# Optimization experiments

Hardware: AMD Instinct MI355X
Metric: run time of the kernel (lower is better)

Reference implementation:

```python
import jax
import jax.numpy as jnp
from jax import lax

D_MODEL = 2048
BATCH = 4
SEQ = 2048
DEPTH = 1

GRID_W = 64
CTX_LEN = 256
HGRN_HEADS = 8
HGRN_HEAD_DIM = 128
HGRN_WIDTH = HGRN_HEADS * HGRN_HEAD_DIM
HGRN_CHUNK = 64
NA_HEADS = 8
NA_HEAD_DIM = 128
NA_WIDTH = NA_HEADS * NA_HEAD_DIM
WIN_R = 8
WIN_C = 16
ROPE_THETA = 10000.0
FFN_HIDDEN = 5632
CONV_W = 3
N_MOD = 6
EPS = 1e-6
IN_COLS = 5 * HGRN_WIDTH + 3 * NA_WIDTH + 2 * D_MODEL


def rmsnorm(x, g):
    xf = x.astype(jnp.float32)
    y = xf * lax.rsqrt(jnp.mean(xf * xf, axis=-1, keepdims=True) + EPS)
    return (y * g.astype(jnp.float32)).astype(x.dtype)


def modulate(h, shift, scale):
    return h * (1.0 + scale) + shift


def split_heads(t, n_heads):
    return t.reshape(t.shape[:-1] + (n_heads, t.shape[-1] // n_heads))


def split_columns(p):
    sizes = (HGRN_WIDTH,) * 5 + (NA_WIDTH,) * 3 + (D_MODEL, D_MODEL)
    outs, off = [], 0
    for s in sizes:
        outs.append(p[..., off:off + s])
        off += s
    return outs


def hgrn2_chunk_scan(q, logf, k, v, s0):
    bsz, L, nh, d = q.shape
    nc = L // HGRN_CHUNK

    def to_chunks(t):
        return t.reshape(bsz, nc, HGRN_CHUNK, nh, d).transpose(1, 0, 3, 2, 4)

    causal = jnp.tril(jnp.ones((HGRN_CHUNK, HGRN_CHUNK), dtype=bool))[:, :, None]

    def step(S, inp):
        qc, gc, kc, vc = inp
        cum = jnp.cumsum(gc, axis=2)
        o_inter = jnp.einsum('bhtk,bhkv->bhtv', qc * jnp.exp(cum), S)
        diff = cum[:, :, :, None, :] - cum[:, :, None, :, :]
        decay = jnp.where(causal, jnp.exp(jnp.where(causal, diff, 0.0)), 0.0)
        scores = jnp.einsum('bhtk,bhsk,bhtsk->bhts', qc, kc, decay)
        o_intra = jnp.einsum('bhts,bhsv->bhtv', scores, vc)
        last = cum[:, :, -1:, :]
        S_new = jnp.exp(last[:, :, 0, :])[..., None] * S + jnp.einsum('bhsk,bhsv->bhkv', kc * jnp.exp(last - cum), vc)
        return S_new, o_inter + o_intra

    s_fin, o = lax.scan(step, s0, (to_chunks(q), to_chunks(logf), to_chunks(k), to_chunks(v)))
    return o.transpose(1, 0, 3, 2, 4).reshape(bsz, L, nh, d), s_fin


def hgrn2_prep(q, f_logit, i_val, lb):
    f = lb + (1.0 - lb) * jax.nn.sigmoid(f_logit.astype(jnp.float32))
    return (split_heads(q.astype(jnp.float32), HGRN_HEADS),
            split_heads(jnp.log(f), HGRN_HEADS),
            split_heads(1.0 - f, HGRN_HEADS),
            split_heads(i_val.astype(jnp.float32), HGRN_HEADS))


def hgrn2_direction(ctx_in, lat_in, lb, reverse):
    ctx_t = hgrn2_prep(ctx_in[0], ctx_in[1], ctx_in[2], lb)
    lat_t = hgrn2_prep(lat_in[0], lat_in[1], lat_in[2], lb)
    if reverse:
        ctx_t = tuple(jnp.flip(t, axis=1) for t in ctx_t)
        lat_t = tuple(jnp.flip(t, axis=1) for t in lat_t)
    bsz = lat_t[0].shape[0]
    s0 = jnp.zeros((bsz, HGRN_HEADS, HGRN_HEAD_DIM, HGRN_HEAD_DIM), jnp.float32)
    o_ctx, s_ctx = hgrn2_chunk_scan(ctx_t[0], ctx_t[1], ctx_t[2], ctx_t[3], s0)
    o_lat, _ = hgrn2_chunk_scan(lat_t[0], lat_t[1], lat_t[2], lat_t[3], s_ctx)
    if reverse:
        o_ctx = jnp.flip(o_ctx, axis=1)
        o_lat = jnp.flip(o_lat, axis=1)
    return o_lat, o_ctx


def hgrn2_readout(o, g, norm_g, dtype):
    on = o * lax.rsqrt(jnp.mean(o * o, axis=-1, keepdims=True) + EPS) * norm_g.astype(jnp.float32)
    y = on.reshape(o.shape[:2] + (HGRN_WIDTH,)) * jax.nn.silu(g.astype(jnp.float32))
    return y.astype(dtype)


def qk_norm(t, g):
    tf = t.astype(jnp.float32)
    return tf * lax.rsqrt(jnp.mean(tf * tf, axis=-1, keepdims=True) + EPS) * g.astype(jnp.float32)


def axial_rope(t):
    L, d = t.shape[1], t.shape[-1]
    pos = jnp.arange(L, dtype=jnp.int32)
    row = (pos // GRID_W).astype(jnp.float32)
    col = (pos % GRID_W).astype(jnp.float32)
    half = d // 2
    nf = half // 2
    inv = ROPE_THETA ** (-jnp.arange(nf, dtype=jnp.float32) / nf)

    def rot(u, p):
        ang = p[:, None] * inv[None, :]
        cos = jnp.cos(ang)[None, :, None, :]
        sin = jnp.sin(ang)[None, :, None, :]
        u1, u2 = u[..., :nf], u[..., nf:]
        return jnp.concatenate([u1 * cos - u2 * sin, u1 * sin + u2 * cos], axis=-1)

    return jnp.concatenate([rot(t[..., :half], row), rot(t[..., half:], col)], axis=-1)


def neighbourhood_attention(q, k, v, k_ctx, v_ctx, rel_bias):
    bsz, L, nh, d = q.shape
    rows = L // GRID_W
    kr = min(WIN_R, rows)
    scale = d ** -0.5
    r = jnp.arange(rows)
    w = jnp.arange(GRID_W)
    row_start = jnp.clip(r - WIN_R // 2, 0, rows - kr)
    row_idx = row_start[:, None] + jnp.arange(kr)[None, :]
    col_start = jnp.clip(w - WIN_C // 2, 0, GRID_W - WIN_C)
    col_in = (w[None, :] >= col_start[:, None]) & (w[None, :] < col_start[:, None] + WIN_C)
    qg = q.reshape(bsz, rows, GRID_W, nh, d)
    kg = k.reshape(bsz, rows, GRID_W, nh, d)[:, row_idx]
    vg = v.reshape(bsz, rows, GRID_W, nh, d)[:, row_idx]
    s_band = jnp.einsum('brchd,brjwhd->bhrcjw', qg, kg).astype(jnp.float32) * scale
    dr = row_idx - r[:, None]
    dc = jnp.clip(w[None, :] - w[:, None], -(WIN_C - 1), WIN_C - 1)
    bias = rel_bias[:, (dr + WIN_R - 1)[:, None, :, None], (dc + WIN_C - 1)[None, :, None, :]]
    s_band = jnp.where(col_in[:, None, :], s_band + bias.astype(jnp.float32)[None], -jnp.inf)
    s_ctx = jnp.einsum('brchd,bnhd->bhrcn', qg, k_ctx).astype(jnp.float32) * scale
    n_band = kr * GRID_W
    s = jnp.concatenate([s_band.reshape(bsz, nh, rows, GRID_W, n_band), s_ctx], axis=-1)
    p = jax.nn.softmax(s, axis=-1)
    p_band = p[..., :n_band].reshape(bsz, nh, rows, GRID_W, kr, GRID_W)
    p_ctx = p[..., n_band:]
    o = jnp.einsum('bhrcjw,brjwhd->brchd', p_band, vg) + jnp.einsum('bhrcn,bnhd->brchd', p_ctx, v_ctx)
    return o.reshape(bsz, L, nh * d)


def context_attention(q, k, v):
    bsz, n, nh, d = q.shape
    s = jnp.einsum('bnhd,bmhd->bhnm', q, k).astype(jnp.float32) * (d ** -0.5)
    p = jax.nn.softmax(s, axis=-1)
    return jnp.einsum('bhnm,bmhd->bnhd', p, v).reshape(bsz, n, nh * d)


def branch_merge(y_a, y_b, gate_a, gate_b, w_a, w_b, w_o):
    z = jax.nn.sigmoid(gate_a) * (y_a @ w_a) + jax.nn.sigmoid(gate_b) * (y_b @ w_b)
    return z @ w_o


def dwconv_centred(u, w, b):
    L = u.shape[1]
    up = jnp.pad(u, ((0, 0), (1, 1), (0, 0)))
    return up[:, 0:L] * w[0] + up[:, 1:L + 1] * w[1] + up[:, 2:L + 2] * w[2] + b


def conv_ffn(h, w1, w3, cw, cb, w2):
    u = dwconv_centred(h @ w1, cw, cb)
    return (jax.nn.silu(u) * (h @ w3)) @ w2


def setup_inputs(seed: int = 0) -> dict:
    key = jax.random.key(seed)
    ks = jax.random.split(key, 24)

    def nrm(k, shape, scale):
        return jax.random.normal(k, shape, jnp.float32) * scale

    return {
        'x': nrm(ks[0], (BATCH, SEQ, D_MODEL), 1.0),
        'c': nrm(ks[1], (BATCH, D_MODEL), 1.0),
        'ctx': nrm(ks[2], (BATCH, CTX_LEN, D_MODEL), 1.0),
        'c_ctx': nrm(ks[3], (D_MODEL,), 1.0),
        'ada_w': nrm(ks[4], (DEPTH, D_MODEL, N_MOD * D_MODEL), D_MODEL ** -0.5),
        'ada_b': nrm(ks[5], (DEPTH, N_MOD * D_MODEL), 0.01),
        'norm1_g': 1.0 + nrm(ks[6], (DEPTH, D_MODEL), 0.02),
        'norm2_g': 1.0 + nrm(ks[7], (DEPTH, D_MODEL), 0.02),
        'w_in': nrm(ks[8], (DEPTH, D_MODEL, IN_COLS), D_MODEL ** -0.5),
        'hgrn_lb_logits': nrm(ks[9], (2, DEPTH + 1, HGRN_WIDTH), 0.5),
        'hgrn_norm_g': 1.0 + nrm(ks[10], (DEPTH, HGRN_HEAD_DIM), 0.02),
        'na_q_norm_g': 1.0 + nrm(ks[11], (DEPTH, NA_HEAD_DIM), 0.02),
        'na_k_norm_g': 1.0 + nrm(ks[12], (DEPTH, NA_HEAD_DIM), 0.02),
        'na_rel_bias': nrm(ks[13], (DEPTH, NA_HEADS, 2 * WIN_R - 1, 2 * WIN_C - 1), 0.1),
        'w_branch_a': nrm(ks[14], (DEPTH, HGRN_WIDTH, D_MODEL), HGRN_WIDTH ** -0.5),
        'w_branch_b': nrm(ks[15], (DEPTH, NA_WIDTH, D_MODEL), NA_WIDTH ** -0.5),
        'w_out': nrm(ks[16], (DEPTH, D_MODEL, D_MODEL), D_MODEL ** -0.5),
        'ffn_w1': nrm(ks[17], (DEPTH, D_MODEL, FFN_HIDDEN), D_MODEL ** -0.5),
        'ffn_w3': nrm(ks[18], (DEPTH, D_MODEL, FFN_HIDDEN), D_MODEL ** -0.5),
        'ffn_conv_w': nrm(ks[19], (DEPTH, CONV_W, FFN_HIDDEN), CONV_W ** -0.5),
        'ffn_conv_b': nrm(ks[20], (DEPTH, FFN_HIDDEN), 0.01),
        'ffn_w2': nrm(ks[21], (DEPTH, FFN_HIDDEN, D_MODEL), FFN_HIDDEN ** -0.5),
    }


def reference(x, c, ctx, c_ctx, ada_w, ada_b, norm1_g, norm2_g, w_in, hgrn_lb_logits, hgrn_norm_g,
              na_q_norm_g, na_k_norm_g, na_rel_bias, w_branch_a, w_branch_b, w_out,
              ffn_w1, ffn_w3, ffn_conv_w, ffn_conv_b, ffn_w2):
    lower_bounds = jnp.cumsum(jax.nn.softmax(hgrn_lb_logits.astype(jnp.float32), axis=1), axis=1)
    xc = ctx
    for l in range(DEPTH):
        last_layer = l == DEPTH - 1
        mod_l = jax.nn.silu(c) @ ada_w[l] + ada_b[l]
        mod_c = jax.nn.silu(c_ctx) @ ada_w[l] + ada_b[l]
        sh1, sc1, g1, sh2, sc2, g2 = [m[:, None, :] for m in jnp.split(mod_l, N_MOD, axis=-1)]
        sh1c, sc1c, g1c, sh2c, sc2c, g2c = jnp.split(mod_c, N_MOD, axis=-1)

        h = modulate(rmsnorm(x, norm1_g[l]), sh1, sc1)
        hc = modulate(rmsnorm(xc, norm1_g[l]), sh1c, sc1c)
        qa, fwa, fba, ia, ga, qn, kn, vn, gta, gtb = split_columns(h @ w_in[l])
        qa_c, fwa_c, fba_c, ia_c, ga_c, qn_c, kn_c, vn_c, gta_c, gtb_c = split_columns(hc @ w_in[l])

        o_lf, o_cf = hgrn2_direction((qa_c, fwa_c, ia_c), (qa, fwa, ia), lower_bounds[0, l], False)
        o_lb, o_cb = hgrn2_direction((qa_c, fba_c, ia_c), (qa, fba, ia), lower_bounds[1, l], True)
        y_a = hgrn2_readout(o_lf + o_lb, ga, hgrn_norm_g[l], x.dtype)

        q_n = axial_rope(qk_norm(split_heads(qn, NA_HEADS), na_q_norm_g[l]))
        k_n = axial_rope(qk_norm(split_heads(kn, NA_HEADS), na_k_norm_g[l]))
        v_n = split_heads(vn, NA_HEADS)
        k_c = qk_norm(split_heads(kn_c, NA_HEADS), na_k_norm_g[l])
        v_c = split_heads(vn_c, NA_HEADS)
        y_b = neighbourhood_attention(q_n, k_n, v_n, k_c, v_c, na_rel_bias[l]).astype(x.dtype)

        x_mid = x + g1 * branch_merge(y_a, y_b, gta, gtb, w_branch_a[l], w_branch_b[l], w_out[l])

        h2 = modulate(rmsnorm(x_mid, norm2_g[l]), sh2, sc2)
        x_new = x_mid + g2 * conv_ffn(h2, ffn_w1[l], ffn_w3[l], ffn_conv_w[l], ffn_conv_b[l], ffn_w2[l])

        if not last_layer:
            y_a_c = hgrn2_readout(o_cf + o_cb, ga_c, hgrn_norm_g[l], x.dtype)
            q_c = qk_norm(split_heads(qn_c, NA_HEADS), na_q_norm_g[l])
# ... rest of the reference not shown
```

## Files before the change

### kernel.hip

```cpp
#include <hip/hip_runtime.h>
#include <cstdio>
#include <cstdint>
#include <cmath>

__device__ __forceinline__ int lane_id() { int l; asm volatile("v_mbcnt_lo_u32_b32 %0, -1, 0\n\tv_mbcnt_hi_u32_b32 %0, -1, %0" : "=v"(l)); return l; }
__device__ __forceinline__ int tid_of(int wave_id) { int t = wave_id * 64 + lane_id(); asm volatile("" : "+v"(t)); return t; }
namespace pg8 {
#define PG8_LAS __attribute__((address_space(3)))
typedef unsigned short bf16_t;
typedef short bf16x8 __attribute__((ext_vector_type(8)));
typedef float f32x4 __attribute__((ext_vector_type(4)));
typedef unsigned u32x4 __attribute__((ext_vector_type(4)));
constexpr int BM = 256, BK = 64, HALF = 128, HTB = HALF * BK * 2  , STAGE_BYTES = 8 * HTB, NXCD = 8, WGM = 8;

__host__ __device__ __forceinline__ int lds_byte(int r, int c) { const int st = (r >> 4) * 2 + (c >> 5), rr = r & 15, cc = c & 31, ob = rr * 64 + cc * 2; return st * 1024 + (ob ^ (((ob >> 9) & 1) << 5)); }
__host__ __device__ __forceinline__ void stage_rc(int b, int& R, int& C) { const int st = b / 1024, sb = b % 1024, swz = sb ^ (((sb >> 9) & 1) << 5); R = (st >> 1) * 16 + swz / 64; C = (st & 1) * 32 + (swz % 64) / 2; }
__host__ __device__ __forceinline__ int perm32(int rho) { const int n = rho >> 4, i = rho & 15; return 8 * (i >> 2) + 4 * n + (i & 3); }

struct Unit { int pm, pn, br; };
struct Gemm { const bf16_t* A; const bf16_t* Bt; int M, N, K; };

struct StaticOrder {
    int nM, nN, nwg, G, c;
    __host__ __device__ void init(int M, int N, int G_, int c_) { nM = M / BM; nN = N / BM; nwg = nM * nN; G = G_; c = c_; }
// ... 160 lines not shown
    return v;
}
__device__ __forceinline__ float wave_max(float v) {
#pragma unroll
    for (int o = 1; o < 64; o <<= 1) v = fmaxf(v, __shfl_xor(v, o));
    return v;
}

constexpr size_t al256(size_t x) { return (x + 255) & ~(size_t)255; }
constexpr size_t WS_CTL   = 0;
constexpr size_t CTL_ZERO_BYTES = 1u << 20;
constexpr size_t WS_ROWSQ = 64 * 1024;
constexpr size_t WS_BIAS2 = WS_ROWSQ + (size_t)ML * 4;
static_assert(WS_BIAS2 + (size_t)4 * 2 * FFN * 4 <= CTL_ZERO_BYTES, "ctl");
constexpr size_t WS_MOD   = CTL_ZERO_BYTES;
constexpr size_t WS_LB    = al256(WS_MOD + (size_t)5 * IN_COLS * 4);
constexpr size_t WS_ROPE  = al256(WS_LB + 2 * WA * 4);
constexpr size_t WS_SMALL_END = al256(WS_ROPE + 2 * 64 * 32 * 4);
constexpr size_t WS_W13T  = al256(WS_SMALL_END);
constexpr size_t WS_W2T   = WS_W13T + (size_t)2 * FFN * D_MODEL * 2;
constexpr size_t WS_WAT   = WS_W2T + (size_t)D_MODEL * FFN * 2;
constexpr size_t WS_WBT   = WS_WAT + (size_t)D_MODEL * WA * 2;
constexpr size_t WS_WOT   = WS_WBT + (size_t)D_MODEL * WA * 2;
constexpr size_t WS_A_END = WS_WOT + (size_t)D_MODEL * D_MODEL * 2;
constexpr size_t SEGB = (size_t)MT * WA * 2;
constexpr size_t WS_QA  = WS_A_END;
constexpr size_t WS_FW  = WS_QA + SEGB;
constexpr size_t WS_FB  = WS_FW + 2 * SEGB;
constexpr size_t WS_IA  = WS_FB + 2 * SEGB;
constexpr size_t WS_GA  = WS_IA + SEGB;
constexpr size_t WS_QN  = WS_GA + (size_t)ML * WA * 2;
constexpr size_t WS_KN  = WS_QN + (size_t)ML * WA * 2;
constexpr size_t WS_VN  = WS_KN + SEGB;
constexpr size_t WS_GTA = WS_VN + SEGB;
constexpr size_t WS_GTB = WS_GTA + (size_t)ML * D_MODEL * 2;
constexpr size_t WS_D_END = WS_GTB + (size_t)ML * D_MODEL * 2;
constexpr size_t WS_WINT = WS_D_END;
constexpr size_t WS_OF   = WS_WINT;
constexpr size_t WS_OB   = WS_OF + (size_t)ML * WA * 2;
constexpr size_t WS_B_END = WS_WINT + (size_t)IN_COLS * D_MODEL * 2;
static_assert(WS_OB + (size_t)ML * WA * 2 <= WS_B_END, "B");
constexpr size_t WS_H   = WS_B_END;
constexpr size_t WS_YA  = WS_H;
constexpr size_t WS_YB  = WS_YA + (size_t)ML * WA * 2;
constexpr size_t WS_C_END = WS_H + (size_t)MT * D_MODEL * 2;
constexpr size_t WS_ACT_END = WS_D_END + (size_t)ML * FFN * 2;
constexpr size_t WS_HIMG = WS_WINT;
constexpr size_t WS_HIMG_END = WS_HIMG + (size_t)64 * 36 * 41472;
constexpr size_t WS_T1 = WS_WINT;
constexpr size_t WS_END0 = WS_C_END > WS_ACT_END ? WS_C_END : WS_ACT_END;
constexpr size_t WS_END = WS_END0 > WS_HIMG_END ? WS_END0 : WS_HIMG_END;
static_assert(WS_END <= 445000000, "ws budget");
constexpr size_t WS_Z   = WS_QA;
constexpr size_t WS_XMG = WS_GTB;
constexpr size_t WS_HALO = WS_QA;
static_assert(WS_HALO + (size_t)32 * 6 * FFN * 4 <= WS_XMG, "HALO overlay");
constexpr size_t WS_ACT = WS_WINT;
static_assert(WS_ACT + (size_t)ML * FFN * 2 <= WS_END, "ACT overlay");

struct Params {
    const float *x, *c, *ctx, *c_ctx, *ada_w, *ada_b, *norm1_g, *norm2_g, *w_in, *lb_logits, *hgrn_norm_g, *q_norm_g, *k_norm_g, *rel_bias,
                *w_a, *w_b, *w_o, *w1, *w3, *conv_w, *conv_b, *w2;
    float* out;
    unsigned char* ws;
    int wave_id, pad;
};

template <bool QKPERM, bool BIAS>
__device__ __forceinline__ void transpose_item(const float* W, int K, int N, bf16* WT, int row_off, LAS float* scr, int item, int lane, const float* sh2 = nullptr, float* bias2 = nullptr) {
    const int nblk = N / 32, kb = item / nblk, nb = item % nblk, k0 = 64 * kb, n0 = 32 * nb;
    if (BIAS) row_off += (n0 >> 7) * 128;
    float wv[32];
#pragma unroll
    for (int i = 0; i < 32; ++i) wv[i] = __builtin_nontemporal_load(W + (size_t)(k0 + 2 * i + (lane >> 5)) * N + n0 + (lane & 31));
#pragma unroll
    for (int i = 0; i < 32; ++i) scr[(2 * i + (lane >> 5)) * 33 + (lane & 31)] = wv[i];
    if (BIAS) {
        float a0 = 0.f, a1 = 0.f, a2 = 0.f, a3 = 0.f;
#pragma unroll
        for (int i = 0; i < 32; ++i) { const int k = k0 + 2 * i + (lane >> 5); const float w = wv[i];
            a0 += w * sh2[0 * IN_COLS + k]; a1 += w * sh2[1 * IN_COLS + k]; a2 += w * sh2[2 * IN_COLS + k]; a3 += w * sh2[3 * IN_COLS + k]; }
        a0 += __shfl_xor(a0, 32); a1 += __shfl_xor(a1, 32); a2 += __shfl_xor(a2, 32); a3 += __shfl_xor(a3, 32);
        if (lane < 32) { float* bp = bias2 + row_off + n0 + lane; atomicAdd(bp, a0); atomicAdd(bp + 2 * FFN, a1); atomicAdd(bp + 4 * FFN, a2); atomicAdd(bp + 6 * FFN, a3); }
    }
    asm volatile("s_waitcnt lgkmcnt(0)" ::: "memory");
    const int c = lane & 7;
#pragma unroll
    for (int j = 0; j < 4; ++j) { const int n = (lane >> 3) + 8 * j; const LAS float* s = scr + (8 * c) * 33 + n;
        u32x4 o; o.x = pk2(s[0 * 33], s[1 * 33]); o.y = pk2(s[2 * 33], s[3 * 33]); o.z = pk2(s[4 * 33], s[5 * 33]); o.w = pk2(s[6 * 33], s[7 * 33]);
        int cdst = n0 + n;
        if (QKPERM && cdst >= 5 * WA && cdst < 7 * WA) cdst = (cdst & ~0x30) | ((cdst & 0x10) << 1) | ((cdst & 0x20) >> 1);
        *(u32x4*)(WT + (size_t)(row_off + cdst) * K + k0 + 8 * c) = o; }
    asm volatile("s_waitcnt lgkmcnt(0)" ::: "memory");
}
__device__ __forceinline__ void phase_wconv_in(const Params& p, LAS unsigned char* lds, int gw, int NGW) {
    const int lane = lane_id(), wave = p.wave_id;
    LAS float* scr = (LAS float*)(lds + wave * 16384);
    constexpr int I_IN = (D_MODEL / 64) * (IN_COLS / 32);
    for (int it = gw; it < I_IN; it += NGW) transpose_item<true, false>(p.w_in, D_MODEL, IN_COLS, (bf16*)(p.ws + WS_WINT), 0, scr, it, lane);
}
__device__ __forceinline__ void phase_wconv_rest(const Params& p, LAS unsigned char* lds, int gw, int NGW) {
    const int lane = lane_id(), wave = p.wave_id;
    LAS float* scr = (LAS float*)(lds + 16384 + wave * 16384);
    constexpr int I_A = (WA / 64) * (D_MODEL / 32), I_O = (D_MODEL / 64) * (D_MODEL / 32), I_1 = (D_MODEL / 64) * (FFN / 32), I_2 = (FFN / 64) * (D_MODEL / 32);
    constexpr int NITEMS = 2 * I_A + I_O + 2 * I_1 + I_2;
    unsigned char* ws = p.ws;
// ... 54 lines not shown
        const float* sh = mod + (size_t)mr * IN_COLS, *scl = sh + D_MODEL;
        f32x4 v[8]; float s = 0.f;
#pragma unroll
        for (int j = 0; j < 8; ++j) { v[j] = *(const f32x4*)(xr + 4 * lane + 256 * j); s += (v[j].x * v[j].x + v[j].y * v[j].y) + (v[j].z * v[j].z + v[j].w * v[j].w); }
        const float rstd = __builtin_amdgcn_rsqf(wave_sum(s) * (1.0f / D_MODEL) + EPS);
#pragma unroll
        for (int j = 0; j < 8; ++j) { const int k = 4 * lane + 256 * j;
            const f32x4 g = *(const f32x4*)(p.norm1_g + k), a = *(const f32x4*)(scl + k), b = *(const f32x4*)(sh + k);
            const f32x4 h = v[j] * rstd * g * (a + 1.0f) + b;
            u32x2 o; o.x = pk2(h.x, h.y); o.y = pk2(h.z, h.w);
            *(u32x2*)(H + (size_t)m * D_MODEL + k) = o; }
    }
}

#define EPI_LOOP_BEGIN \
    _Pragma("unroll") for (int ai = 0; ai < 2; ++ai) _Pragma("unroll") for (int m = 0; m < 4; ++m) { const int row = u.pm * 256 + ai * 128 + wr * 64 + m * 16 + fr; \
    _Pragma("unroll") for (int bj = 0; bj < 2; ++bj) _Pragma("unroll") for (int n = 0; n < 2; ++n) { const int col = u.pn * 256 + bj * 128 + wc * 32 + n * 16 + fq * 4; const f32x4 v = acc[ai][bj][m][n];
#define EPI_LOOP_END } }

struct EpiInProj {
    static constexpr bool PERM = false, AFTER_DRAIN = false;
    unsigned char* ws; LAS unsigned char* lds; const float* qg; const float* kg;
    __device__ __forceinline__ void operator()(const f32x4 (&acc)[2][2][4][2], const pg8::Unit& u, int wr, int wc, int fr, int fq) const {
        { const int l_ = lane_id(); fr = l_ & 15; fq = l_ >> 4; }
        const int seg = u.pn >> 2;
        const bool ctxrow = u.pm >= ML / 256;
        const float* lb = (const float*)(ws + WS_LB);
        if (seg == 1 || seg == 2) {
            float* F = (float*)(ws + (seg == 1 ? WS_FW : WS_FB)); const float* lbd = lb + (seg - 1) * WA;
            f32x4 lbv[2][2];
#pragma unroll
            for (int bj = 0; bj < 2; ++bj)
#pragma unroll
                for (int n = 0; n < 2; ++n) lbv[bj][n] = *(const f32x4*)(lbd + u.pn * 256 + bj * 128 + wc * 32 + n * 16 + fq * 4 - seg * WA);
            EPI_LOOP_BEGIN
                const int c = col - seg * WA; const f32x4 l = lbv[bj][n]; f32x4 o;
                o.x = __logf(l.x + (1.0f - l.x) * sigmoidf_(v.x)); o.y = __logf(l.y + (1.0f - l.y) * sigmoidf_(v.y));
                o.z = __logf(l.z + (1.0f - l.z) * sigmoidf_(v.z)); o.w = __logf(l.w + (1.0f - l.w) * sigmoidf_(v.w));
                *(f32x4*)(F + (size_t)row * WA + c) = o;
            EPI_LOOP_END
        } else if (seg == 7) {
            bf16* VT = (bf16*)(ws + WS_VN);
            EPI_LOOP_BEGIN
                const int c = col - 7 * WA; const int hh = c >> 7, d = c & 127;
                int bb, tok; if (row < ML) { bb = row / SEQ; tok = row % SEQ; } else { bb = (row - ML) / CTX; tok = SEQ + (row - ML) % CTX; }
                bf16* o = VT + ((size_t)(bb * NHEAD + hh) * HD + d) * VT_PITCH + tok;
                o[0] = (bf16)f2bf(v.x); o[VT_PITCH] = (bf16)f2bf(v.y); o[2 * VT_PITCH] = (bf16)f2bf(v.z); o[3 * VT_PITCH] = (bf16)f2bf(v.w);
            EPI_LOOP_END
        } else if (seg == 5 || seg == 6) {
            if (ctxrow && seg == 5) return;
            LAS float* ssq = (LAS float*)(lds + 131072);
            const float* gn = (seg == 5) ? qg : kg; const float* rt = (const float*)(ws + WS_ROPE);
            bf16* O = (bf16*)(ws + (seg == 5 ? WS_QN : WS_KN));
#pragma unroll
            for (int ai = 0; ai < 2; ++ai)
#pragma unroll
                for (int m = 0; m < 4; ++m)
#pragma unroll
                    for (int bj = 0; bj < 2; ++bj) { const f32x4 a = acc[ai][bj][m][0], b = acc[ai][bj][m][1];
                        float sq = (a.x * a.x + a.y * a.y) + (a.z * a.z + a.w * a.w) + (b.x * b.x + b.y * b.y) + (b.z * b.z + b.w * b.w);
                        sq += __shfl_xor(sq, 16); sq += __shfl_xor(sq, 32);
                        if (fq == 0) ssq[((ai * 128 + wr * 64 + m * 16 + fr) * 2 + bj) * 4 + wc] = sq; }
            asm volatile("s_waitcnt lgkmcnt(0)" ::: "memory"); __builtin_amdgcn_s_barrier(); asm volatile("" ::: "memory");
            const int H = wc >> 1, jj = 16 * (wc & 1) + 4 * fq;
            const f32x4 g0 = *(const f32x4*)(gn + 64 * H + jj), g1 = *(const f32x4*)(gn + 64 * H + 32 + jj);
#pragma unroll
            for (int ai = 0; ai < 2; ++ai)
#pragma unroll
                for (int m = 0; m < 4; ++m) { const int rl = ai * 128 + wr * 64 + m * 16 + fr; const int row = u.pm * 256 + rl;
                    f32x4 cs = (f32x4){1.f, 1.f, 1.f, 1.f}, sn = (f32x4){0.f, 0.f, 0.f, 0.f};
                    if (!ctxrow) { const int t = row & (SEQ - 1); const int pos = (H == 0) ? (t >> 6) : (t & 63); cs = *(const f32x4*)(rt + pos * 32 + jj); sn = *(const f32x4*)(rt + 2048 + pos * 32 + jj); }
#pragma unroll
                    for (int bj = 0; bj < 2; ++bj) { const f32x4 s4 = *(const LAS f32x4*)(ssq + (rl * 2 + bj) * 4);
                        const float rstd = __builtin_amdgcn_rsqf(((s4.x + s4.y) + (s4.z + s4.w)) * (1.0f / HD) + EPS);
                        const f32x4 u1 = acc[ai][bj][m][0] * rstd * g0, u2 = acc[ai][bj][m][1] * rstd * g1;
                        const f32x4 o1 = u1 * cs - u2 * sn, o2 = u1 * sn + u2 * cs;
                        bf16* op = O + (size_t)row * WA + (u.pn & 3) * 256 + bj * 128 + wc * 32 + fq * 4;
                        u32x2 w1; w1.x = pk2(o1.x, o1.y); w1.y = pk2(o1.z, o1.w); *(u32x2*)op = w1;
                        u32x2 w2; w2.x = pk2(o2.x, o2.y); w2.y = pk2(o2.z, o2.w); *(u32x2*)(op + 16) = w2; }
                    asm volatile("" ::: "memory"); }
            asm volatile("s_waitcnt lgkmcnt(0)" ::: "memory"); __builtin_amdgcn_s_barrier(); asm volatile("" ::: "memory");
        } else if (seg == 0 || seg == 3) {
            if (ctxrow && seg == 0) return;
            bf16* O = (bf16*)(ws + (seg == 0 ? WS_QA : WS_IA));
            EPI_LOOP_BEGIN
                const int c = col - seg * WA; u32x2 o; o.x = pk2(v.x, v.y); o.y = pk2(v.z, v.w);
                *(u32x2*)(O + (size_t)row * WA + c) = o;
            EPI_LOOP_END
        } else if (seg == 4) {
            if (ctxrow) return;
            bf16* O = (bf16*)(ws + WS_GA);
            EPI_LOOP_BEGIN
                const int c = col - seg * WA; u32x2 o; o.x = pk2(siluf_(v.x), siluf_(v.y)); o.y = pk2(siluf_(v.z), siluf_(v.w));
                *(u32x2*)(O + (size_t)row * WA + c) = o;
            EPI_LOOP_END
        } else {
            if (ctxrow) return;
            const bool isa = seg < 10;
            bf16* O = (bf16*)(ws + (isa ? WS_GTA : WS_GTB)); const int cbase = isa ? 8 * WA : 10 * WA;
            EPI_LOOP_BEGIN
                const int c = col - cbase; u32x2 o; o.x = pk2(sigmoidf_(v.x), sigmoidf_(v.y)); o.y = pk2(sigmoidf_(v.z), sigmoidf_(v.w));
                *(u32x2*)(O + (size_t)row * D_MODEL + c) = o;
            EPI_LOOP_END
        }
    }
};

constexpr int CTX_UNITS = (MC / 256) * 20;
struct InProjOrder : pg8::StaticOrder {
    __device__ bool next(int i, pg8::Unit& u) const {
        if (pg8::StaticOrder::next(i, u)) return true;
        const long L = (long)i * G + c - nwg; if (L < 0 || L >= CTX_UNITS) return false;
        const int t = (int)L, j = t % 20; u.pm = ML / 256 + t / 20; u.pn = (j < 12) ? 4 + j : 12 + j; u.br = 0; return true; }
};
struct MergeOrder : pg8::StaticOrder {
    const bf16* A1; const bf16* B1;
    __device__ bool next(int i, pg8::Unit& u) const { if (!pg8::StaticOrder::next(i >> 1, u)) return false; u.br = i & 1; return true; }
    __device__ __forceinline__ const char* a_base(const pg8::Gemm& g, const pg8::Unit& u, size_t tstep) const { return (const char*)(u.br ? A1 : g.A) + (size_t)u.pm * tstep; }
    __device__ __forceinline__ const char* b_base(const pg8::Gemm& g, const pg8::Unit& u, size_t tstep) const { return (const char*)(u.br ? B1 : g.Bt) + (size_t)u.pn * tstep; }
};
#define EPI_BATCH_BEGIN _Pragma("unroll") for (int ai = 0; ai < 2; ++ai) _Pragma("unroll") for (int mh = 0; mh < 4; mh += 2) {
#define EPI_BATCH_END }
#define EPI_VEC_LOOP _Pragma("unroll") for (int m2 = 0; m2 < 2; ++m2) _Pragma("unroll") for (int bj = 0; bj < 2; ++bj) _Pragma("unroll") for (int n = 0; n < 2; ++n)
#define EPI_VEC_IDX const int m = mh + m2, vi = (m2 * 2 + bj) * 2 + n; const int row = u.pm * 256 + ai * 128 + wr * 64 + m * 16 + fr, col = u.pn * 256 + bj * 128 + wc * 32 + n * 16 + fq * 4; (void)vi
#define EPI_WVEC_LOOP _Pragma("unroll") for (int m2 = 0; m2 < 2; ++m2) _Pragma("unroll") for (int bj = 0; bj < 2; ++bj)
#define EPI_WVEC_IDX const int m = mh + m2, wi = m2 * 2 + bj; const int row = u.pm * 256 + ai * 128 + wr * 64 + m * 16 + fr, col = u.pn * 256 + bj * 128 + wc * 32 + fq * 8; const unsigned off = (unsigned)(row * D_MODEL + col); (void)wi; (void)off
#define EPI_PIPE_IDX(b_) const int ai = (b_) >> 1, mh = 2 * ((b_) & 1); (void)ai; (void)mh
struct EpiMerge {
    static constexpr bool PERM = true, AFTER_DRAIN = false;
    unsigned char* ws; bf16* tmp;
    __device__ __forceinline__ void operator()(const f32x4 (&acc)[2][2][4][2], const pg8::Unit& u, int wr, int wc, int fr, int fq) const {
        { const int l_ = lane_id(); fr = l_ & 15; fq = l_ >> 4; }
        if (u.br == 0) {
            const bf16* G = (const bf16*)(ws + WS_GTA);
            u32x4 gv[4][4];
#pragma unroll
            for (int b = 0; b < 4; ++b) { EPI_PIPE_IDX(b); EPI_WVEC_LOOP { EPI_WVEC_IDX; gv[b][wi] = *(const u32x4*)(G + off); } }
#pragma unroll
            for (int b = 0; b < 4; ++b) { EPI_PIPE_IDX(b); EPI_WVEC_LOOP { EPI_WVEC_IDX; const u32x4 g = gv[b][wi]; const f32x4 v0 = acc[ai][bj][m][0], v1 = acc[ai][bj][m][1];
                    u32x4 o; o.x = pk2(bflo(g.x) * v0.x, bfhi(g.x) * v0.y); o.y = pk2(bflo(g.y) * v0.z, bfhi(g.y) * v0.w);
                    o.z = pk2(bflo(g.z) * v1.x, bfhi(g.z) * v1.y); o.w = pk2(bflo(g.w) * v1.z, bfhi(g.w) * v1.w);
                    *(u32x4*)(tmp + off) = o; } }
        } else {
            const bf16* G = (const bf16*)(ws + WS_GTB); bf16* Z = (bf16*)(ws + WS_Z);
            u32x4 gv[2][4], tv[2][4];
            { EPI_PIPE_IDX(0); EPI_WVEC_LOOP { EPI_WVEC_IDX; gv[0][wi] = *(const u32x4*)(G + off); tv[0][wi] = *(const u32x4*)(tmp + off); } }
#pragma unroll
            for (int b = 0; b < 4; ++b) {
                if (b < 3) { EPI_PIPE_IDX(b + 1); EPI_WVEC_LOOP { EPI_WVEC_IDX; gv[(b + 1) & 1][wi] = *(const u32x4*)(G + off); tv[(b + 1) & 1][wi] = *(const u32x4*)(tmp + off); } }
                { EPI_PIPE_IDX(b); EPI_WVEC_LOOP { EPI_WVEC_IDX; const u32x4 g = gv[b & 1][wi], t = tv[b & 1][wi]; const f32x4 v0 = acc[ai][bj][m][0], v1 = acc[ai][bj][m][1];
                    u32x4 o; o.x = pk2(bflo(t.x) + bflo(g.x) * v0.x, bfhi(t.x) + bfhi(g.x) * v0.y); o.y = pk2(bflo(t.y) + bflo(g.y) * v0.z, bfhi(t.y) + bfhi(g.y) * v0.w);
                    o.z = pk2(bflo(t.z) + bflo(g.z) * v1.x, bfhi(t.z) + bfhi(g.z) * v1.y); o.w = pk2(bflo(t.w) + bflo(g.w) * v1.z, bfhi(t.w) + bfhi(g.w) * v1.w);
                    *(u32x4*)(Z + off) = o; } }
            }
        }
    }
};
struct EpiOutProj {
    static constexpr bool PERM = true, AFTER_DRAIN = false;
    unsigned char* ws; const float* x; const float* norm2_g; float* out;
    __device__ __forceinline__ void operator()(const f32x4 (&acc)[2][2][4][2], const pg8::Unit& u, int wr, int wc, int fr, int fq) const {
        { const int l_ = lane_id(); fr = l_ & 15; fq = l_ >> 4; }
        const float* mod = (const float*)(ws + WS_MOD); bf16* XMG = (bf16*)(ws + WS_XMG); float* rowsq = (float*)(ws + WS_ROWSQ);
        const int bb = (u.pm * 256) / SEQ;
        const float* g1 = mod + (size_t)bb * IN_COLS + 2 * D_MODEL, *sc2 = mod + (size_t)bb * IN_COLS + 4 * D_MODEL;
        float ss[2][4];
#pragma unroll
        for (int ai = 0; ai < 2; ++ai)
#pragma unroll
            for (int m = 0; m < 4; ++m) ss[ai][m] = 0.f;
#pragma unroll
        for (int bj = 0; bj < 2; ++bj) {
            const int col = u.pn * 256 + bj * 128 + wc * 32 + fq * 8;
            const f32x4 cg0 = *(const f32x4*)(g1 + col), cg1 = *(const f32x4*)(g1 + col + 4), ch0 = *(const f32x4*)(sc2 + col), ch1 = *(const f32x4*)(sc2 + col + 4);
            f32x4 xv[2][4][2];
#pragma unroll
            for (int ai = 0; ai < 2; ++ai)
#pragma unroll
                for (int m = 0; m < 4; ++m) { const unsigned off = (unsigned)((u.pm * 256 + ai * 128 + wr * 64 + m * 16 + fr) * D_MODEL + col); xv[ai][m][0] = *(const f32x4*)((const char*)x + off * 4u); xv[ai][m][1] = *(const f32x4*)((const char*)x + off * 4u + 16); }
#pragma unroll
            for (int ai = 0; ai < 2; ++ai)
#pragma unroll
                for (int m = 0; m < 4; ++m) { const unsigned off = (unsigned)((u.pm * 256 + ai * 128 + wr * 64 + m * 16 + fr) * D_MODEL + col);
                    const f32x4 xm0 = xv[ai][m][0] + cg0 * acc[ai][bj][m][0], xm1 = xv[ai][m][1] + cg1 * acc[ai][bj][m][1];
                    *(f32x4*)((char*)out + off * 4u) = xm0; *(f32x4*)((char*)out + off * 4u + 16) = xm1;
                    ss[ai][m] += ((xm0.x * xm0.x + xm0.y * xm0.y) + (xm0.z * xm0.z + xm0.w * xm0.w)) + ((xm1.x * xm1.x + xm1.y * xm1.y) + (xm1.z * xm1.z + xm1.w * xm1.w));
                    const f32x4 h0 = xm0 * ch0, h1 = xm1 * ch1;
                    u32x4 o; o.x = pk2(h0.x, h0.y); o.y = pk2(h0.z, h0.w); o.z = pk2(h1.x, h1.y); o.w = pk2(h1.z, h1.w);
                    *(u32x4*)((char*)XMG + off * 2u) = o; }
        }
#pragma unroll
        for (int ai = 0; ai < 2; ++ai)
#pragma unroll
            for (int m = 0; m < 4; ++m) { float t = ss[ai][m]; t += __shfl_xor(t, 16); t += __shfl_xor(t, 32);
                if (fq == 0) atomicAdd(rowsq + u.pm * 256 + ai * 128 + wr * 64 + m * 16 + fr, t); }
    }
};
__device__ __forceinline__ float dpp_ror1(float v) { return __builtin_bit_cast(float, __builtin_amdgcn_update_dpp(0, __builtin_bit_cast(int, v), 0x121, 0xf, 0xf, false)); }
__device__ __forceinline__ float dpp_rol1(float v) { return __builtin_bit_cast(float, __builtin_amdgcn_update_dpp(0, __builtin_bit_cast(int, v), 0x12f, 0xf, 0xf, false)); }
__device__ __forceinline__ f32x4 ror1_4(const f32x4 v) { return (f32x4){dpp_ror1(v.x), dpp_ror1(v.y), dpp_ror1(v.z), dpp_ror1(v.w)}; }
__device__ __forceinline__ f32x4 rol1_4(const f32x4 v) { return (f32x4){dpp_rol1(v.x), dpp_rol1(v.y), dpp_rol1(v.z), dpp_rol1(v.w)}; }
struct EpiFfnUp {
    static constexpr bool PERM = true, AFTER_DRAIN = false;
    unsigned char* ws; LAS unsigned char* lds; const float* cw; const float* cb;
    __device__ __forceinline__ void operator()(const f32x4 (&acc_c)[2][2][4][2], const pg8::Unit& u, int wr, int wc, int fr, int fq) const {
        f32x4 (&acc)[2][2][4][2] = const_cast<f32x4 (&)[2][2][4][2]>(acc_c);
        { const int l_ = lane_id(); fr = l_ & 15; fq = l_ >> 4; }
        const float* rowsq = (const float*)(ws + WS_ROWSQ); bf16* ACT = (bf16*)(ws + WS_ACT); float* HALO = (float*)(ws + WS_HALO) + (size_t)u.pm * 6 * FFN;
        const int b = (u.pm * 256) / SEQ; const float* bias2 = (const float*)(ws + WS_BIAS2) + (size_t)b * 2 * FFN + u.pn * 256;
        const int cl = wc * 32 + fq * 8, ch0 = u.pn * 128 + cl;
        LAS float* X = (LAS float*)(lds + 131072);
#pragma unroll
        for (int ai = 0; ai < 2; ++ai)
#pragma unroll
            for (int m = 0; m < 4; ++m) { const int row = u.pm * 256 + ai * 128 + wr * 64 + m * 16 + fr;
                const float rstd = __builtin_amdgcn_rsqf(rowsq[row] * (1.0f / D_MODEL) + EPS);
#pragma unroll
                for (int bj = 0; bj < 2; ++bj)
#pragma unroll
                    for (int n = 0; n < 2; ++n) acc[ai][bj][m][n] = acc[ai][bj][m][n] * rstd + *(const f32x4*)(bias2 + bj * 128 + cl + 4 * n); }
#pragma unroll
        for (int ai = 0; ai < 2; ++ai) { const int bi = 2 * ai + wr;
            if (fr == 0) {
#pragma unroll
                for (int n = 0; n < 2; ++n) *(LAS f32x4*)(X + (bi * 2 + 0) * 128 + cl + 4 * n) = acc[ai][0][0][n]; }
            if (fr == 15) {
#pragma unroll
                for (int n = 0; n < 2; ++n) *(LAS f32x4*)(X + (bi * 2 + 1) * 128 + cl + 4 * n) = acc[ai][0][3][n]; } }
        asm volatile("s_waitcnt lgkmcnt(0)" ::: "memory"); __builtin_amdgcn_s_barrier(); asm volatile("" ::: "memory");
        if (wr == 0 && fr < 2) {
#pragma unroll
            for (int n = 0; n < 2; ++n) { *(f32x4*)(HALO + (size_t)fr * FFN + ch0 + 4 * n) = acc[0][0][0][n]; if (fr == 0) *(f32x4*)(HALO + (size_t)4 * FFN + ch0 + 4 * n) = acc[0][1][0][n]; } }
        if (wr == 1 && fr >= 14) {
#pragma unroll
            for (int n = 0; n < 2; ++n) { *(f32x4*)(HALO + (size_t)(fr - 12) * FFN + ch0 + 4 * n) = acc[1][0][3][n]; if (fr == 15) *(f32x4*)(HALO + (size_t)5 * FFN + ch0 + 4 * n) = acc[1][1][3][n]; } }
        f32x4 w0[2], w1[2], w2[2], cbv[2];
#pragma unroll
        for (int n = 0; n < 2; ++n) { w0[n] = *(const f32x4*)(cw + ch0 + 4 * n); w1[n] = *(const f32x4*)(cw + FFN + ch0 + 4 * n); w2[n] = *(const f32x4*)(cw + 2 * FFN + ch0 + 4 * n); cbv[n] = *(const f32x4*)(cb + ch0 + 4 * n); }
#pragma unroll
        for (int ai = 0; ai < 2; ++ai) { const int bi = 2 * ai + wr;
#pragma unroll
            for (int m = 0; m < 4; ++m) { u32x4 o;
#pragma unroll
                for (int n = 0; n < 2; ++n) { const f32x4 cur = acc[ai][0][m][n];
                    f32x4 pu, nd;
                    if (m > 0) pu = ror1_4(acc[ai][0][m > 0 ? m - 1 : 0][n]); else pu = (bi > 0) ? *(const LAS f32x4*)(X + ((bi - 1) * 2 + 1) * 128 + cl + 4 * n) : (f32x4){0.f, 0.f, 0.f, 0.f};
                    if (m < 3) nd = rol1_4(acc[ai][0][m < 3 ? m + 1 : 3][n]); else nd = (bi < 3) ? *(const LAS f32x4*)(X + ((bi + 1) * 2 + 0) * 128 + cl + 4 * n) : (f32x4){0.f, 0.f, 0.f, 0.f};
                    const f32x4 ps = ror1_4(cur), ns = rol1_4(cur);
                    const f32x4 prev = (fr > 0) ? ps : pu, next = (fr < 15) ? ns : nd;
                    const f32x4 uu = w0[n] * prev + w1[n] * cur + w2[n] * next + cbv[n]; const f32x4 gt = acc[ai][1][m][n];
                    f32x4 r; r.x = siluf_(uu.x) * gt.x; r.y = siluf_(uu.y) * gt.y; r.z = siluf_(uu.z) * gt.z; r.w = siluf_(uu.w) * gt.w;
                    if (n == 0) { o.x = pk2(r.x, r.y); o.y = pk2(r.z, r.w); } else { o.z = pk2(r.x, r.y); o.w = pk2(r.z, r.w); } }
                const int rl = ai * 128 + wr * 64 + m * 16 + fr;
                if (rl != 0 && rl != 255) *(u32x4*)(ACT + (size_t)(u.pm * 256 + rl) * FFN + ch0) = o; } }
    }
};
__device__ __forceinline__ void halo_fix(const Params& p, int pm, int tid) {
    const float* HB = (const float*)(p.ws + WS_HALO); const float* H = HB + (size_t)pm * 6 * FFN; bf16* ACT = (bf16*)(p.ws + WS_ACT);
    for (int ch = tid; ch < FFN; ch += NTHREADS) {
        const float w0 = p.conv_w[ch], w1 = p.conv_w[FFN + ch], w2 = p.conv_w[2 * FFN + ch], cbv = p.conv_b[ch];
        const float pv = (pm & 7) ? HB[((size_t)(pm - 1) * 6 + 3) * FFN + ch] : 0.f; const float nx = ((pm & 7) != 7) ? HB[((size_t)(pm + 1) * 6 + 0) * FFN + ch] : 0.f;
        const float ut = w0 * pv + w1 * H[ch] + w2 * H[FFN + ch] + cbv; const float ub = w0 * H[2 * FFN + ch] + w1 * H[3 * FFN + ch] + w2 * nx + cbv;
        ACT[(size_t)(pm * 256) * FFN + ch] = (bf16)f2bf(siluf_(ut) * H[4 * FFN + ch]); ACT[(size_t)(pm * 256 + 255) * FFN + ch] = (bf16)f2bf(siluf_(ub) * H[5 * FFN + ch]);
    }
}
struct EpiFfnDown {
    static constexpr bool PERM = true, AFTER_DRAIN = false;
    unsigned char* ws; float* out;
    __device__ __forceinline__ void operator()(const f32x4 (&acc)[2][2][4][2], const pg8::Unit& u, int wr, int wc, int fr, int fq) const {
        { const int l_ = lane_id(); fr = l_ & 15; fq = l_ >> 4; }
        const float* mod = (const float*)(ws + WS_MOD); const int bb = (u.pm * 256) / SEQ; const float* g2 = mod + (size_t)bb * IN_COLS + 5 * D_MODEL;
        f32x4 cg[2][2];
#pragma unroll
        for (int bj = 0; bj < 2; ++bj)
#pragma unroll
            for (int n = 0; n < 2; ++n) cg[bj][n] = *(const f32x4*)(g2 + u.pn * 256 + bj * 128 + wc * 32 + fq * 8 + 4 * n);
        f32x4 xv[2][4][2];
        { EPI_PIPE_IDX(0); EPI_WVEC_LOOP { EPI_WVEC_IDX; xv[0][wi][0] = *(const f32x4*)(out + off); xv[0][wi][1] = *(const f32x4*)(out + off + 4); } }
#pragma unroll
        for (int b = 0; b < 4; ++b) {
            if (b < 3) { EPI_PIPE_IDX(b + 1); EPI_WVEC_LOOP { EPI_WVEC_IDX; xv[(b + 1) & 1][wi][0] = *(const f32x4*)(out + off); xv[(b + 1) & 1][wi][1] = *(const f32x4*)(out + off + 4); } }
            EPI_PIPE_IDX(b);
            EPI_WVEC_LOOP { EPI_WVEC_IDX; *(f32x4*)(out + off) = xv[b & 1][wi][0] + cg[bj][0] * acc[ai][bj][m][0]; *(f32x4*)(out + off + 4) = xv[b & 1][wi][1] + cg[bj][1] * acc[ai][bj][m][1]; }
        }
    }
};

#define XB_TMO      128
#define XB_XCNT(j)  (256  + 64 * (j))
#define XB_XSUB(j)  (1280 + 64 * (j))
#define XB_XGEN(j)  (2304 + 64 * (j))
#define XB_TOP      3328
#define XB_TOPGEN   3392
#define XCD_BAR_WORDS 3456
#define XB_SPIN_CAP (1u << 18)

__device__ __forceinline__ unsigned xb_ld(unsigned* p)              { return __hip_atomic_load(p, __ATOMIC_RELAXED, __HIP_MEMORY_SCOPE_AGENT); }
__device__ __forceinline__ unsigned xb_add(unsigned* p, unsigned v) { return __hip_atomic_fetch_add(p, v, __ATOMIC_RELAXED, __HIP_MEMORY_SCOPE_AGENT); }
__device__ __forceinline__ unsigned xb_xcc_id() { return (unsigned)__builtin_amdgcn_s_getreg((3 << 11) | 20) & 0xFu; }
#define XB_SPIN(cond, bar) do { unsigned _sp = 0; while (cond) { __builtin_amdgcn_s_sleep(1); \
    if ((++_sp & 255u) == 0u) { if (xb_ld(&(bar)[XB_TMO])) break; if (_sp > XB_SPIN_CAP) { atomicAdd(&(bar)[XB_TMO], 1u); break; } } } } while (0)

struct XcdBarrier {
    unsigned* bar; unsigned x; int wave;
    volatile LAS unsigned* st;
};

__device__ __forceinline__ XcdBarrier xcd_barrier_post(unsigned* bar, volatile LAS unsigned* st, int wave_id) {
    XcdBarrier b; b.bar = bar; b.x = xb_xcc_id(); b.st = st; b.wave = wave_id;
    if (wave_id == 0 && lane_id() == 0) (void)xb_add(&bar[XB_XCNT(b.x)], 1u);
    return b;
}
__device__ __forceinline__ void xcd_barrier_complete(unsigned* bar, unsigned x, unsigned& nloc, unsigned& nx) {
    const unsigned G = gridDim.x * gridDim.y * gridDim.z;
    unsigned sum, cnt, mine, sp = 0u;
    for (;;) {
        sum = 0u; cnt = 0u; mine = 0u;
#pragma unroll
        for (unsigned j = 0; j < 16; ++j) { const unsigned c = xb_ld(&bar[XB_XCNT(j)]); sum += c; cnt += (c > 0u) ? 1u : 0u; mine = (j == x) ? c : mine; }
        if (sum == G) break;
        __builtin_amdgcn_s_sleep(1);
        if ((++sp & 255u) == 0u) { if (xb_ld(&bar[XB_TMO])) break; if (sp > XB_SPIN_CAP) { atomicAdd(&bar[XB_TMO], 1u); break; } }
    }
    nloc = mine > 0u ? mine : 1u; nx = cnt > 0u ? cnt : 1u;
}

__device__ __forceinline__ void xcd_barrier(const XcdBarrier& b) {
    asm volatile("s_waitcnt vmcnt(0)" ::: "memory");
    __syncthreads();
    if (b.wave == 0 && lane_id() == 0) {
        unsigned* bar = b.bar;
        __builtin_amdgcn_s_waitcnt(0);
        unsigned nloc = b.st[0], nx = b.st[1];
        if (nloc == 0u) { xcd_barrier_complete(bar, b.x, nloc, nx); b.st[0] = nloc; b.st[1] = nx; }
        const unsigned old = xb_add(&bar[XB_XSUB(b.x)], 1u);
        const unsigned gen = old / nloc;
// ... 492 lines not shown
```

Before: 1.290 ms.

## Store mid-residual stream as bf16 scratch and hoist epilogue loads before barriers

The out-projection epilogue now writes the mid-block residual x_mid as bf16 into a scratch buffer instead of fp32 into the output, and the FFN-down epilogue reads it back from that buffer. This halves the bytes of that round trip and removes a read-modify-write of the output. It also hoists the rope cos/sin loads, the QK-norm gains and the conv weights ahead of the barriers, and moves the halo stores after the main activation stores, to hide load latency. The cost is extra register pressure and bf16 rounding of the residual stream, which changes numerics relative to the fp32 residual.

```diff
diff --git a/kernel.hip b/kernel.hip
--- a/kernel.hip
+++ b/kernel.hip
@@ -236,6 +236,7 @@
 constexpr size_t WS_END = WS_END0 > WS_HIMG_END ? WS_END0 : WS_HIMG_END;
 static_assert(WS_END <= 445000000, "ws budget");
 constexpr size_t WS_Z   = WS_QA;
+constexpr size_t WS_XM16 = WS_GTA;
 constexpr size_t WS_XMG = WS_GTB;
 constexpr size_t WS_HALO = WS_QA;
 static_assert(WS_HALO + (size_t)32 * 6 * FFN * 4 <= WS_XMG, "HALO overlay");
@@ -396,6 +397,15 @@
             LAS float* ssq = (LAS float*)(lds + 131072);
             const float* gn = (seg == 5) ? qg : kg; const float* rt = (const float*)(ws + WS_ROPE);
             bf16* O = (bf16*)(ws + (seg == 5 ? WS_QN : WS_KN));
+            const int H = wc >> 1, jj = 16 * (wc & 1) + 4 * fq;
+            const f32x4 g0 = *(const f32x4*)(gn + 64 * H + jj), g1 = *(const f32x4*)(gn + 64 * H + 32 + jj);
+            f32x4 csv[2][4], snv[2][4];
+#pragma unroll
+            for (int ai = 0; ai < 2; ++ai)
+#pragma unroll
+                for (int m = 0; m < 4; ++m) { csv[ai][m] = (f32x4){1.f, 1.f, 1.f, 1.f}; snv[ai][m] = (f32x4){0.f, 0.f, 0.f, 0.f};
+                    if (!ctxrow) { const int t = (u.pm * 256 + ai * 128 + wr * 64 + m * 16 + fr) & (SEQ - 1); const int pos = (H == 0) ? (t >> 6) : (t & 63);
+                        csv[ai][m] = *(const f32x4*)(rt + pos * 32 + jj); snv[ai][m] = *(const f32x4*)(rt + 2048 + pos * 32 + jj); } }
 #pragma unroll
             for (int ai = 0; ai < 2; ++ai)
 #pragma unroll
@@ -406,14 +416,11 @@
                         sq += __shfl_xor(sq, 16); sq += __shfl_xor(sq, 32);
                         if (fq == 0) ssq[((ai * 128 + wr * 64 + m * 16 + fr) * 2 + bj) * 4 + wc] = sq; }
             asm volatile("s_waitcnt lgkmcnt(0)" ::: "memory"); __builtin_amdgcn_s_barrier(); asm volatile("" ::: "memory");
-            const int H = wc >> 1, jj = 16 * (wc & 1) + 4 * fq;
-            const f32x4 g0 = *(const f32x4*)(gn + 64 * H + jj), g1 = *(const f32x4*)(gn + 64 * H + 32 + jj);
 #pragma unroll
             for (int ai = 0; ai < 2; ++ai)
 #pragma unroll
                 for (int m = 0; m < 4; ++m) { const int rl = ai * 128 + wr * 64 + m * 16 + fr; const int row = u.pm * 256 + rl;
-                    f32x4 cs = (f32x4){1.f, 1.f, 1.f, 1.f}, sn = (f32x4){0.f, 0.f, 0.f, 0.f};
-                    if (!ctxrow) { const int t = row & (SEQ - 1); const int pos = (H == 0) ? (t >> 6) : (t & 63); cs = *(const f32x4*)(rt + pos * 32 + jj); sn = *(const f32x4*)(rt + 2048 + pos * 32 + jj); }
+                    const f32x4 cs = csv[ai][m], sn = snv[ai][m];
 #pragma unroll
                     for (int bj = 0; bj < 2; ++bj) { const f32x4 s4 = *(const LAS f32x4*)(ssq + (rl * 2 + bj) * 4);
                         const float rstd = __builtin_amdgcn_rsqf(((s4.x + s4.y) + (s4.z + s4.w)) * (1.0f / HD) + EPS);
@@ -505,7 +512,7 @@
     unsigned char* ws; const float* x; const float* norm2_g; float* out;
     __device__ __forceinline__ void operator()(const f32x4 (&acc)[2][2][4][2], const pg8::Unit& u, int wr, int wc, int fr, int fq) const {
         { const int l_ = lane_id(); fr = l_ & 15; fq = l_ >> 4; }
-        const float* mod = (const float*)(ws + WS_MOD); bf16* XMG = (bf16*)(ws + WS_XMG); float* rowsq = (float*)(ws + WS_ROWSQ);
+        const float* mod = (const float*)(ws + WS_MOD); bf16* XMG = (bf16*)(ws + WS_XMG); bf16* XM = (bf16*)(ws + WS_XM16); float* rowsq = (float*)(ws + WS_ROWSQ);
         const int bb = (u.pm * 256) / SEQ;
         const float* g1 = mod + (size_t)bb * IN_COLS + 2 * D_MODEL, *sc2 = mod + (size_t)bb * IN_COLS + 4 * D_MODEL;
         float ss[2][4];
@@ -527,7 +534,7 @@
 #pragma unroll
                 for (int m = 0; m < 4; ++m) { const unsigned off = (unsigned)((u.pm * 256 + ai * 128 + wr * 64 + m * 16 + fr) * D_MODEL + col);
                     const f32x4 xm0 = xv[ai][m][0] + cg0 * acc[ai][bj][m][0], xm1 = xv[ai][m][1] + cg1 * acc[ai][bj][m][1];
-                    *(f32x4*)((char*)out + off * 4u) = xm0; *(f32x4*)((char*)out + off * 4u + 16) = xm1;
+                    { u32x4 o; o.x = pk2(xm0.x, xm0.y); o.y = pk2(xm0.z, xm0.w); o.z = pk2(xm1.x, xm1.y); o.w = pk2(xm1.z, xm1.w); *(u32x4*)((char*)XM + off * 2u) = o; }
                     ss[ai][m] += ((xm0.x * xm0.x + xm0.y * xm0.y) + (xm0.z * xm0.z + xm0.w * xm0.w)) + ((xm1.x * xm1.x + xm1.y * xm1.y) + (xm1.z * xm1.z + xm1.w * xm1.w));
                     const f32x4 h0 = xm0 * ch0, h1 = xm1 * ch1;
                     u32x4 o; o.x = pk2(h0.x, h0.y); o.y = pk2(h0.z, h0.w); o.z = pk2(h1.x, h1.y); o.w = pk2(h1.z, h1.w);
@@ -537,7 +544,7 @@
         for (int ai = 0; ai < 2; ++ai)
 #pragma unroll
             for (int m = 0; m < 4; ++m) { float t = ss[ai][m]; t += __shfl_xor(t, 16); t += __shfl_xor(t, 32);
-                if (fq == 0) atomicAdd(rowsq + u.pm * 256 + ai * 128 + wr * 64 + m * 16 + fr, t); }
+                if (fq == 0) atomicAdd((float*)((char*)rowsq + (unsigned)(u.pm * 256 + ai * 128 + wr * 64 + m * 16 + fr) * 4u), t); }
     }
 };
 __device__ __forceinline__ float dpp_ror1(float v) { return __builtin_bit_cast(float, __builtin_amdgcn_update_dpp(0, __builtin_bit_cast(int, v), 0x121, 0xf, 0xf, false)); }
@@ -563,6 +570,9 @@
                 for (int bj = 0; bj < 2; ++bj)
 #pragma unroll
                     for (int n = 0; n < 2; ++n) acc[ai][bj][m][n] = acc[ai][bj][m][n] * rstd + *(const f32x4*)(bias2 + bj * 128 + cl + 4 * n); }
+        f32x4 w0[2], w1[2], w2[2], cbv[2];
+#pragma unroll
+        for (int n = 0; n < 2; ++n) { w0[n] = *(const f32x4*)(cw + ch0 + 4 * n); w1[n] = *(const f32x4*)(cw + FFN + ch0 + 4 * n); w2[n] = *(const f32x4*)(cw + 2 * FFN + ch0 + 4 * n); cbv[n] = *(const f32x4*)(cb + ch0 + 4 * n); }
 #pragma unroll
         for (int ai = 0; ai < 2; ++ai) { const int bi = 2 * ai + wr;
             if (fr == 0) {
@@ -572,15 +582,6 @@
 #pragma unroll
                 for (int n = 0; n < 2; ++n) *(LAS f32x4*)(X + (bi * 2 + 1) * 128 + cl + 4 * n) = acc[ai][0][3][n]; } }
         asm volatile("s_waitcnt lgkmcnt(0)" ::: "memory"); __builtin_amdgcn_s_barrier(); asm volatile("" ::: "memory");
-        if (wr == 0 && fr < 2) {
-#pragma unroll
-            for (int n = 0; n < 2; ++n) { *(f32x4*)(HALO + (size_t)fr * FFN + ch0 + 4 * n) = acc[0][0][0][n]; if (fr == 0) *(f32x4*)(HALO + (size_t)4 * FFN + ch0 + 4 * n) = acc[0][1][0][n]; } }
-        if (wr == 1 && fr >= 14) {
-#pragma unroll
-            for (int n = 0; n < 2; ++n) { *(f32x4*)(HALO + (size_t)(fr - 12) * FFN + ch0 + 4 * n) = acc[1][0][3][n]; if (fr == 15) *(f32x4*)(HALO + (size_t)5 * FFN + ch0 + 4 * n) = acc[1][1][3][n]; } }
-        f32x4 w0[2], w1[2], w2[2], cbv[2];
-#pragma unroll
-        for (int n = 0; n < 2; ++n) { w0[n] = *(const f32x4*)(cw + ch0 + 4 * n); w1[n] = *(const f32x4*)(cw + FFN + ch0 + 4 * n); w2[n] = *(const f32x4*)(cw + 2 * FFN + ch0 + 4 * n); cbv[n] = *(const f32x4*)(cb + ch0 + 4 * n); }
 #pragma unroll
         for (int ai = 0; ai < 2; ++ai) { const int bi = 2 * ai + wr;
 #pragma unroll
@@ -597,6 +598,12 @@
                     if (n == 0) { o.x = pk2(r.x, r.y); o.y = pk2(r.z, r.w); } else { o.z = pk2(r.x, r.y); o.w = pk2(r.z, r.w); } }
                 const int rl = ai * 128 + wr * 64 + m * 16 + fr;
                 if (rl != 0 && rl != 255) *(u32x4*)(ACT + (size_t)(u.pm * 256 + rl) * FFN + ch0) = o; } }
+        if (wr == 0 && fr < 2) {
+#pragma unroll
+            for (int n = 0; n < 2; ++n) { *(f32x4*)(HALO + (size_t)fr * FFN + ch0 + 4 * n) = acc[0][0][0][n]; if (fr == 0) *(f32x4*)(HALO + (size_t)4 * FFN + ch0 + 4 * n) = acc[0][1][0][n]; } }
+        if (wr == 1 && fr >= 14) {
+#pragma unroll
+            for (int n = 0; n < 2; ++n) { *(f32x4*)(HALO + (size_t)(fr - 12) * FFN + ch0 + 4 * n) = acc[1][0][3][n]; if (fr == 15) *(f32x4*)(HALO + (size_t)5 * FFN + ch0 + 4 * n) = acc[1][1][3][n]; } }
     }
 };
 __device__ __forceinline__ void halo_fix(const Params& p, int pm, int tid) {
@@ -613,19 +620,20 @@
     unsigned char* ws; float* out;
     __device__ __forceinline__ void operator()(const f32x4 (&acc)[2][2][4][2], const pg8::Unit& u, int wr, int wc, int fr, int fq) const {
         { const int l_ = lane_id(); fr = l_ & 15; fq = l_ >> 4; }
-        const float* mod = (const float*)(ws + WS_MOD); const int bb = (u.pm * 256) / SEQ; const float* g2 = mod + (size_t)bb * IN_COLS + 5 * D_MODEL;
+        const float* mod = (const float*)(ws + WS_MOD); const int bb = (u.pm * 256) / SEQ; const float* g2 = mod + (size_t)bb * IN_COLS + 5 * D_MODEL; const bf16* XM = (const bf16*)(ws + WS_XM16);
         f32x4 cg[2][2];
 #pragma unroll
         for (int bj = 0; bj < 2; ++bj)
 #pragma unroll
             for (int n = 0; n < 2; ++n) cg[bj][n] = *(const f32x4*)(g2 + u.pn * 256 + bj * 128 + wc * 32 + fq * 8 + 4 * n);
-        f32x4 xv[2][4][2];
-        { EPI_PIPE_IDX(0); EPI_WVEC_LOOP { EPI_WVEC_IDX; xv[0][wi][0] = *(const f32x4*)(out + off); xv[0][wi][1] = *(const f32x4*)(out + off + 4); } }
-#pragma unroll
-        for (int b = 0; b < 4; ++b) {
-            if (b < 3) { EPI_PIPE_IDX(b + 1); EPI_WVEC_LOOP { EPI_WVEC_IDX; xv[(b + 1) & 1][wi][0] = *(const f32x4*)(out + off); xv[(b + 1) & 1][wi][1] = *(const f32x4*)(out + off + 4); } }
-            EPI_PIPE_IDX(b);
-            EPI_WVEC_LOOP { EPI_WVEC_IDX; *(f32x4*)(out + off) = xv[b & 1][wi][0] + cg[bj][0] * acc[ai][bj][m][0]; *(f32x4*)(out + off + 4) = xv[b & 1][wi][1] + cg[bj][1] * acc[ai][bj][m][1]; }
+        u32x4 xv[4][4];
+#pragma unroll
+        for (int b = 0; b < 4; ++b) { EPI_PIPE_IDX(b); EPI_WVEC_LOOP { EPI_WVEC_IDX; xv[b][wi] = *(const u32x4*)((const char*)XM + off * 2u); } }
+#pragma unroll
+        for (int b = 0; b < 4; ++b) { EPI_PIPE_IDX(b);
+            EPI_WVEC_LOOP { EPI_WVEC_IDX; const u32x4 xw = xv[b][wi];
+                const f32x4 x0 = (f32x4){bflo(xw.x), bfhi(xw.x), bflo(xw.y), bfhi(xw.y)}, x1 = (f32x4){bflo(xw.z), bfhi(xw.z), bflo(xw.w), bfhi(xw.w)};
+                *(f32x4*)((char*)out + off * 4u) = x0 + cg[bj][0] * acc[ai][bj][m][0]; *(f32x4*)((char*)out + off * 4u + 16) = x1 + cg[bj][1] * acc[ai][bj][m][1]; }
         }
     }
 };
```

Result: no change. 1.274 ms (-1.3%).
